# Optimization experiments

Measured on AMD Instinct MI355X. Metric: run time of the kernel, lower is better.

The kernel has to match this reference:

```python
"""Hybrid streaming-encoder block (DEPTH layers, chunk-causal).

Each layer (DeepNorm post-normalisation):
  proj = x @ W_in            one combined input projection, columns partitioned into
                             [ret q | ret k | ret v | ret gate | mla c_q | mla c_kv | mla k_rope]
  head group A: multi-scale retention (RetNet), chunkwise-recurrent form, rotary q/k,
                per-head GroupNorm, swish output gate
  head group B: multi-head latent attention (DeepSeek-V3): low-rank c_q / c_kv with RMSNorm,
                per-head up-projections, decoupled rotary key shared across heads,
                block-causal chunk mask, swept in 128-query blocks
  x = LN(alpha * x + concat(A, B) @ W_out)
  x = LN(alpha * x + relu(x @ W_up)^2 @ W_down)
Inputs:  x (BATCH, SEQ, D_MODEL) float32, positions (BATCH, SEQ) int32, per-layer weights
         stacked on a leading DEPTH axis.
Output:  (BATCH, SEQ, D_MODEL).
"""
import jax, jax.numpy as jnp
from jax import lax
import numpy as np

D_MODEL = 2048
BATCH = 4
SEQ = 4096
DEPTH = 1

CHUNK = 64
Q_BLOCK = 128
RET_HEADS = D_MODEL // 256
RET_DK = 128
RET_DV = 128
RET_QK = RET_HEADS * RET_DK
RET_WIDTH = RET_HEADS * RET_DV
MLA_HEADS = D_MODEL // 256
MLA_NOPE = 128
MLA_ROPE = 64
MLA_DV = 128
MLA_Q_RANK = 768
MLA_KV_RANK = 512
MLA_WIDTH = MLA_HEADS * MLA_DV
MIX_WIDTH = RET_WIDTH + MLA_WIDTH
IN_SIZES = (RET_QK, RET_QK, RET_WIDTH, RET_WIDTH, MLA_Q_RANK, MLA_KV_RANK, MLA_ROPE)
IN_WIDTH = RET_QK * 2 + RET_WIDTH * 2 + MLA_Q_RANK + MLA_KV_RANK + MLA_ROPE
D_FF = 4 * D_MODEL
ROPE_BASE = 10000.0
EPS = 1e-5
DEEPNORM_ALPHA = (2.0 * DEPTH) ** 0.25
DEEPNORM_BETA = (8.0 * DEPTH) ** -0.25


def _layer_norm(x, g, b):
    xf = x.astype(jnp.float32)
    mu = jnp.mean(xf, axis=-1, keepdims=True)
    var = jnp.mean(jnp.square(xf - mu), axis=-1, keepdims=True)
    return ((xf - mu) * lax.rsqrt(var + EPS) * g + b).astype(x.dtype)


def _rms_norm(x, g):
    xf = x.astype(jnp.float32)
    return (xf * lax.rsqrt(jnp.mean(jnp.square(xf), axis=-1, keepdims=True) + EPS) * g).astype(x.dtype)


def _rope(x, positions):
    d = x.shape[-1]
    inv = ROPE_BASE ** (-jnp.arange(0, d, 2, dtype=jnp.float32) / d)
    ang = positions.astype(jnp.float32)[..., None] * inv
    ang = ang.reshape(ang.shape[:2] + (1,) * (x.ndim - 3) + ang.shape[-1:])
    cos, sin = jnp.cos(ang), jnp.sin(ang)
    xf = x.astype(jnp.float32)
    x1, x2 = xf[..., : d // 2], xf[..., d // 2:]
    return jnp.concatenate([x1 * cos - x2 * sin, x1 * sin + x2 * cos], axis=-1).astype(x.dtype)


def _retention(q, k, v):
    """Chunk-causal multi-scale retention, chunkwise-recurrent form.
    D[n, m] = gamma_h^|n-m| if chunk(m) <= chunk(n) else 0.
    q, k: (B, S, H, dk); v: (B, S, H, dv) -> (B, S, H, dv)"""
    B, S, H, dk = q.shape
    dv = v.shape[-1]
    nc = S // CHUNK
    dt = q.dtype
    q = q.reshape(B, nc, CHUNK, H, dk).transpose(0, 3, 1, 2, 4)
    k = k.reshape(B, nc, CHUNK, H, dk).transpose(0, 3, 1, 2, 4) * (dk ** -0.5)
    v = v.reshape(B, nc, CHUNK, H, dv).transpose(0, 3, 1, 2, 4)
    log_g = jnp.log1p(-jnp.exp2(-5.0 - jnp.arange(H, dtype=jnp.float32)))
    idx = jnp.arange(CHUNK, dtype=jnp.float32)
    intra_decay = jnp.exp(log_g[:, None, None] * jnp.abs(idx[:, None] - idx[None, :])).astype(dt)
    k_decay = jnp.exp(log_g[:, None] * (CHUNK - 1 - idx)).astype(dt)
    q_decay = jnp.exp(log_g[:, None] * (idx + 1.0)).astype(dt)
    chunk_decay = jnp.exp(log_g * CHUNK).astype(dt)[:, None, None]
    scores = jnp.einsum('bhnid,bhnjd->bhnij', q, k) * intra_decay[:, None]
    intra = jnp.einsum('bhnij,bhnje->bhnie', scores, v)
    kv = jnp.einsum('bhnjd,bhnje->nbhde', k * k_decay[:, None, :, None], v)

    def step(state, kv_c):
        return chunk_decay * state + kv_c, state

    _, s_prev = lax.scan(step, jnp.zeros((B, H, dk, dv), kv.dtype), kv)
    cross = jnp.einsum('bhnid,nbhde->bhnie', q * q_decay[:, None, :, None], s_prev)
    return (intra + cross).transpose(0, 2, 3, 1, 4).reshape(B, S, H, dv)


def _mla(c_q, c_kv, k_r, positions, q_norm_g, w_uq, kv_norm_g, w_uk, w_uv):
    """Multi-head latent attention with decoupled rotary key, block-causal chunk mask.
    c_q: (B, S, Q_RANK); c_kv: (B, S, KV_RANK); k_r: (B, S, ROPE) -> (B, S, H*DV)"""
    B, S, _ = c_q.shape
    H = MLA_HEADS
    q = (_rms_norm(c_q, q_norm_g) @ w_uq).reshape(B, S, H, MLA_NOPE + MLA_ROPE)
    q_nope = q[..., :MLA_NOPE]
    q_rope = _rope(q[..., MLA_NOPE:], positions)
    ckv = _rms_norm(c_kv, kv_norm_g)
    k_nope = (ckv @ w_uk).reshape(B, S, H, MLA_NOPE)
    v = (ckv @ w_uv).reshape(B, S, H, MLA_DV)
    k_rope = _rope(k_r, positions)
    scale = (MLA_NOPE + MLA_ROPE) ** -0.5
    nqb = S // Q_BLOCK
    qn = q_nope.reshape(B, nqb, Q_BLOCK, H, MLA_NOPE).transpose(1, 0, 3, 2, 4)
    qr = q_rope.reshape(B, nqb, Q_BLOCK, H, MLA_ROPE).transpose(1, 0, 3, 2, 4)
    k_chunk = jnp.arange(S) // CHUNK

    def block(args):
        qn_b, qr_b, start = args
        s = (jnp.einsum('bhqd,bkhd->bhqk', qn_b, k_nope)
             + jnp.einsum('bhqd,bkd->bhqk', qr_b, k_rope)).astype(jnp.float32) * scale
        q_chunk = (start + jnp.arange(Q_BLOCK)) // CHUNK
        mask = k_chunk[None, :] <= q_chunk[:, None]
        p = jax.nn.softmax(jnp.where(mask, s, -jnp.inf), axis=-1).astype(v.dtype)
        return jnp.einsum('bhqk,bkhd->bqhd', p, v)

    out = lax.map(block, (qn, qr, jnp.arange(nqb, dtype=jnp.int32) * Q_BLOCK))
    return out.transpose(1, 0, 2, 3, 4).reshape(B, S, H * MLA_DV)


def setup_inputs(seed: int = 0) -> dict:
    key = jax.random.key(seed)
    ks = jax.random.split(key, 16)
    f32 = jnp.float32
    x = jax.random.normal(ks[0], (BATCH, SEQ, D_MODEL), f32)
    offset = jax.random.randint(ks[1], (BATCH, 1), 0, 1024, dtype=jnp.int32)
    positions = offset + jnp.arange(SEQ, dtype=jnp.int32)[None, :]
    col_scale = jnp.concatenate([
        jnp.ones((2 * RET_QK,), f32),
        jnp.full((RET_WIDTH,), DEEPNORM_BETA, f32),
        jnp.ones((IN_WIDTH - 2 * RET_QK - RET_WIDTH,), f32)])
    w_in = jax.random.normal(ks[2], (DEPTH, D_MODEL, IN_WIDTH), f32) * (D_MODEL ** -0.5) * col_scale
    q_norm_g = 1.0 + 0.02 * jax.random.normal(ks[3], (DEPTH, MLA_Q_RANK), f32)
    w_uq = jax.random.normal(ks[4], (DEPTH, MLA_Q_RANK, MLA_HEADS * (MLA_NOPE + MLA_ROPE)), f32) * (MLA_Q_RANK ** -0.5)
    kv_norm_g = 1.0 + 0.02 * jax.random.normal(ks[5], (DEPTH, MLA_KV_RANK), f32)
    w_uk = jax.random.normal(ks[6], (DEPTH, MLA_KV_RANK, MLA_HEADS * MLA_NOPE), f32) * (MLA_KV_RANK ** -0.5)
    w_uv = jax.random.normal(ks[7], (DEPTH, MLA_KV_RANK, MLA_HEADS * MLA_DV), f32) * (MLA_KV_RANK ** -0.5) * DEEPNORM_BETA
    ret_gn_g = 1.0 + 0.02 * jax.random.normal(ks[8], (DEPTH, RET_WIDTH), f32)
    w_out = jax.random.normal(ks[9], (DEPTH, MIX_WIDTH, D_MODEL), f32) * (MIX_WIDTH ** -0.5) * DEEPNORM_BETA
    ln1_g = 1.0 + 0.02 * jax.random.normal(ks[10], (DEPTH, D_MODEL), f32)
    ln1_b = 0.02 * jax.random.normal(ks[11], (DEPTH, D_MODEL), f32)
    w_up = jax.random.normal(ks[12], (DEPTH, D_MODEL, D_FF), f32) * (D_MODEL ** -0.5) * DEEPNORM_BETA
    w_down = jax.random.normal(ks[13], (DEPTH, D_FF, D_MODEL), f32) * (D_FF ** -0.5) * DEEPNORM_BETA
    ln2_g = 1.0 + 0.02 * jax.random.normal(ks[14], (DEPTH, D_MODEL), f32)
    ln2_b = 0.02 * jax.random.normal(ks[15], (DEPTH, D_MODEL), f32)
    return {'x': x, 'positions': positions, 'w_in': w_in, 'q_norm_g': q_norm_g, 'w_uq': w_uq,
            'kv_norm_g': kv_norm_g, 'w_uk': w_uk, 'w_uv': w_uv, 'ret_gn_g': ret_gn_g,
            'w_out': w_out, 'ln1_g': ln1_g, 'ln1_b': ln1_b, 'w_up': w_up, 'w_down': w_down,
            'ln2_g': ln2_g, 'ln2_b': ln2_b}


def reference(x, positions, w_in, q_norm_g, w_uq, kv_norm_g, w_uk, w_uv, ret_gn_g,
              w_out, ln1_g, ln1_b, w_up, w_down, ln2_g, ln2_b):
    B, S, _ = x.shape
    split_idx = [int(i) for i in np.cumsum(IN_SIZES)[:-1]]
    for l in range(DEPTH):
        proj = x @ w_in[l]
        rq, rk, rv, rg, cq, ckv, kr = jnp.split(proj, split_idx, axis=-1)
        rq = _rope(rq.reshape(B, S, RET_HEADS, RET_DK), positions)
        rk = _rope(rk.reshape(B, S, RET_HEADS, RET_DK), positions)
        ret = _retention(rq, rk, rv.reshape(B, S, RET_HEADS, RET_DV)).astype(jnp.float32)
        mu = jnp.mean(ret, axis=-1, keepdims=True)
        var = jnp.mean(jnp.square(ret - mu), axis=-1, keepdims=True)
        ret = ((ret - mu) * lax.rsqrt(var + EPS)).reshape(B, S, RET_WIDTH) * ret_gn_g[l]
        ret_out = (jax.nn.silu(rg.astype(jnp.float32)) * ret).astype(x.dtype)
        mla_out = _mla(cq, ckv, kr, positions, q_norm_g[l], w_uq[l], kv_norm_g[l], w_uk[l], w_uv[l])
        mix = jnp.concatenate([ret_out, mla_out], axis=-1) @ w_out[l]
        x = _layer_norm(DEEPNORM_ALPHA * x + mix, ln1_g[l], ln1_b[l])
        h = jnp.square(jax.nn.relu(x @ w_up[l])) @ w_down[l]
        x = _layer_norm(DEEPNORM_ALPHA * x + h, ln2_g[l], ln2_b[l])
    return x
```

## Files before the change

### kernel.hip

```cpp
#include <hip/hip_runtime.h>
#include <hip/hip_cooperative_groups.h>
#include <cstdio>
#include <cstdint>
namespace cg = cooperative_groups;

typedef unsigned short bf16_t;
typedef short bf16x8 __attribute__((ext_vector_type(8)));
typedef float f32x16 __attribute__((ext_vector_type(16)));
typedef float f32x4 __attribute__((ext_vector_type(4)));
typedef unsigned u32x4 __attribute__((ext_vector_type(4)));
typedef unsigned u32x2 __attribute__((ext_vector_type(2)));

constexpr int NB = 4, SEQ = 4096, T = NB * SEQ, DM = 2048;
constexpr int CH = 64, NCH = SEQ / CH;
constexpr int RH = 8, RD = 128;
constexpr int MH = 8, NOPE = 128, ROPE = 64, MDV = 128, QKD = NOPE + ROPE;
constexpr int QR = 768, KVR = 512;
constexpr int INW = 5440, INWP = 5632;
constexpr int DFF = 8192;
constexpr int C_RQ = 0, C_RK = 1024, C_RV = 2048, C_RG = 3072, C_CQ = 4096, C_CKV = 4864, C_KR = 5376;
constexpr float EPS = 1e-5f;
constexpr float ALPHA = 1.189207115002721f;
constexpr float MLA_SCALE_LOG2E = 0.07216878364870322f * 1.4426950408889634f;
constexpr float RK_SCALE = 0.08838834764831845f;

constexpr size_t MiB = 1u << 20;
constexpr size_t WS_WIN = 1 * MiB;
constexpr size_t WS_WUQ = 23 * MiB;
constexpr size_t WS_WUKV = 26 * MiB;
constexpr size_t WS_WOUT = 28 * MiB;
constexpr size_t WS_WUP = 36 * MiB;
constexpr size_t WS_WDN = 68 * MiB;
constexpr size_t WS_R128 = 100 * MiB;
constexpr size_t WS_R64 = 108 * MiB;
constexpr size_t WS_RINVQ = 112 * MiB;
constexpr size_t WS_RINVKV = 112 * MiB + 65536;
constexpr size_t WS_XB = 113 * MiB;
constexpr size_t WS_SP = 113 * MiB;
constexpr size_t WS_RQ = 177 * MiB, WS_RK = 209 * MiB, WS_RV = 241 * MiB, WS_RG = 273 * MiB;
constexpr size_t WS_MQ = 305 * MiB;
constexpr size_t WS_MKN = 353 * MiB;
constexpr size_t WS_KR = 385 * MiB;
constexpr size_t WS_MV = 387 * MiB;
constexpr size_t WS_CQ = 419 * MiB;
constexpr size_t WS_CKV = 443 * MiB;
constexpr size_t WS_MIX = 448 * MiB;
constexpr size_t WS_X1B = 448 * MiB;
constexpr size_t WS_HDN = 113 * MiB;
constexpr size_t WS_END = 512 * MiB;

constexpr int NTHREADS = 512;
constexpr int LDS_BYTES = 147456;

struct Params {
    const float* x; const int* pos; const float* w_in; const float* q_norm_g; const float* w_uq; const float* kv_norm_g;
    const float* w_uk; const float* w_uv; const float* ret_gn_g; const float* w_out; const float* ln1_g; const float* ln1_b;
    const float* w_up; const float* w_down; const float* ln2_g; const float* ln2_b;
    float* out; unsigned char* ws;
    int ph_lo, ph_hi;
};

__device__ __forceinline__ unsigned f2bf(float f) { unsigned u = __float_as_uint(f); return (u + 0x7fffu + ((u >> 16) & 1u)) >> 16; }
__device__ __forceinline__ float bf2f(unsigned v) { return __uint_as_float(v << 16); }
__device__ __forceinline__ unsigned pk2(float lo, float hi) { return f2bf(lo) | (f2bf(hi) << 16); }
__device__ __forceinline__ int crow(int r, int hi) { return (r & 3) + 8 * (r >> 2) + 4 * hi; }
__device__ __forceinline__ float wave_sum(float v) {
#pragma unroll
    for (int o = 1; o < 64; o <<= 1) v += __shfl_xor(v, o);
    return v;
}
__device__ __forceinline__ float wave_max(float v) {
#pragma unroll
    for (int o = 1; o < 64; o <<= 1) v = fmaxf(v, __shfl_xor(v, o));
    return v;
}

__device__ __forceinline__ int d128(int p) { return 64 * ((p >> 2) & 1) + 16 * (p >> 5) + 4 * ((p >> 3) & 3) + (p & 3); }
__device__ __forceinline__ int d64(int p) { return 32 * ((p >> 2) & 1) + 16 * (p >> 5) + 4 * ((p >> 3) & 3) + (p & 3); }
template <int MODE> __device__ __forceinline__ int src_col(int r) {
    if (MODE == 1) {
        if (r < C_RV) return (r & ~127) + d128(r & 127);
        if (r < C_KR) return r;
        if (r < INW) return C_KR + d64(r - C_KR);
        return -1;
    } else if (MODE == 2) {
        if (r < MH * NOPE) return (r >> 7) * QKD + (r & 127);
        const int rr = r - MH * NOPE; return (rr >> 6) * QKD + NOPE + d64(rr & 63);
    }
    return r;
// ... 50 lines not shown
        r64[i] = make_float2(cosf(ang), sinf(ang));
    }
}

namespace pg8 {
#define PG8_LAS __attribute__((address_space(3)))
constexpr int BM = 256, BK = 64, HALF = 128, HTB = HALF * BK * 2  , STAGE_BYTES = 8 * HTB, NXCD = 8, WGM = 8;

__host__ __device__ __forceinline__ int lds_byte(int r, int c) { const int st = (r >> 4) * 2 + (c >> 5), rr = r & 15, cc = c & 31, ob = rr * 64 + cc * 2; return st * 1024 + (ob ^ (((ob >> 9) & 1) << 5)); }
__host__ __device__ __forceinline__ void stage_rc(int b, int& R, int& C) { const int st = b / 1024, sb = b % 1024, swz = sb ^ (((sb >> 9) & 1) << 5); R = (st >> 1) * 16 + swz / 64; C = (st & 1) * 32 + (swz % 64) / 2; }
__host__ __device__ __forceinline__ int perm32(int rho) { const int n = rho >> 4, i = rho & 15; return 8 * (i >> 2) + 4 * n + (i & 3); }

struct Unit { int pm, pn; };
struct Gemm { const bf16_t* A; const bf16_t* Bt; int M, N, K; };

struct StaticOrder {
    int nM, nN, nwg, G, c;
    __host__ __device__ void init(int M, int N, int G_, int c_) { nM = M / BM; nN = N / BM; nwg = nM * nN; G = G_; c = c_; }
    __host__ __device__ bool next(int i, Unit& u) const {
        const long L = (long)i * G + c; if (L >= nwg) return false;
        int wgid = (int)L; { const int q = nwg / NXCD, r = nwg % NXCD, xcd = wgid % NXCD, off = wgid / NXCD; wgid = (xcd < r ? xcd * (q + 1) : r * (q + 1) + (xcd - r) * q) + off; }
        const int nig = WGM * nN, gid = wgid / nig, fm = gid * WGM, gsz = (nM - fm) < WGM ? (nM - fm) : WGM;
        u.pm = fm + ((wgid % nig) % gsz); u.pn = (wgid % nig) / gsz; return true;
    }
    __device__ __forceinline__ void a_ready(const Unit&) const {}
    __device__ __forceinline__ void done(const Unit&) const {}
};

__device__ __forceinline__ unsigned cvt_pk_bf16(float lo, float hi) { unsigned r; asm volatile("v_cvt_pk_bf16_f32 %0, %1, %2" : "=v"(r) : "v"(lo), "v"(hi)); return r; }
__device__ __forceinline__ u32x4 pack8(f32x4 v0, f32x4 v1) { u32x4 w; w.x = cvt_pk_bf16(v0[0], v0[1]); w.y = cvt_pk_bf16(v0[2], v0[3]); w.z = cvt_pk_bf16(v1[0], v1[1]); w.w = cvt_pk_bf16(v1[2], v1[3]); return w; }

struct EpiProj {
    static constexpr bool PERM = true, AFTER_DRAIN = false;
    unsigned char* ws;
    __device__ __forceinline__ void operator()(const f32x4 (&acc)[2][2][4][2], const Unit& u, int wr, int wc, int fr, int fq) const {
        const int row0 = u.pm * BM + wr * 64 + fr, pn = u.pn;
        if (pn < 8) {
            const float* r128 = (const float*)(ws + WS_R128);
            bf16_t* dst = (bf16_t*)(ws + (pn < 4 ? WS_RQ : WS_RK)) + (size_t)((pn & 3) * BM + wc * 32 + 8 * fq);
#pragma unroll
            for (int ai = 0; ai < 2; ++ai)
#pragma unroll
                for (int m = 0; m < 4; ++m) { const int row = row0 + ai * HALF + m * 16;
                    const float* tp = r128 + ((size_t)row * 64 + 16 * wc + 4 * fq) * 2; const f32x4 t0 = *(const f32x4*)tp, t1 = *(const f32x4*)(tp + 4);
                    const f32x4 c = {t0[0], t0[2], t1[0], t1[2]}, sn = {t0[1], t0[3], t1[1], t1[3]};
#pragma unroll
                    for (int bj = 0; bj < 2; ++bj) { const f32x4 x1 = acc[ai][bj][m][0], x2 = acc[ai][bj][m][1];
                        *(u32x4*)(dst + (size_t)row * 1024 + bj * HALF) = pack8(x1 * c - x2 * sn, x1 * sn + x2 * c); } }
        } else if (pn < 21) {
            size_t wo; int ld, cb;
            if (pn < 12) { wo = WS_RV; ld = 1024; cb = (pn - 8) * BM; } else if (pn < 16) { wo = WS_RG; ld = 1024; cb = (pn - 12) * BM; }
            else if (pn < 19) { wo = WS_CQ; ld = QR; cb = (pn - 16) * BM; } else { wo = WS_CKV; ld = KVR; cb = (pn - 19) * BM; }
            bf16_t* dst = (bf16_t*)(ws + wo) + cb + wc * 32 + 8 * fq;
#pragma unroll
            for (int ai = 0; ai < 2; ++ai)
#pragma unroll
                for (int m = 0; m < 4; ++m) { const int row = row0 + ai * HALF + m * 16;
#pragma unroll
                    for (int bj = 0; bj < 2; ++bj) *(u32x4*)(dst + (size_t)row * ld + bj * HALF) = pack8(acc[ai][bj][m][0], acc[ai][bj][m][1]); }
        } else if (wc < 2) {
            const float* r64 = (const float*)(ws + WS_R64); bf16_t* kr = (bf16_t*)(ws + WS_KR);
#pragma unroll
            for (int ai = 0; ai < 2; ++ai)
#pragma unroll
                for (int m = 0; m < 4; ++m) { const int row = row0 + ai * HALF + m * 16;
                    const float* tp = r64 + ((size_t)row * 32 + 16 * wc + 4 * fq) * 2; const f32x4 t0 = *(const f32x4*)tp, t1 = *(const f32x4*)(tp + 4);
                    const f32x4 c = {t0[0], t0[2], t1[0], t1[2]}, sn = {t0[1], t0[3], t1[1], t1[3]};
                    const f32x4 x1 = acc[ai][0][m][0], x2 = acc[ai][0][m][1];
                    *(u32x4*)(kr + (size_t)row * 64 + wc * 32 + 8 * fq) = pack8(x1 * c - x2 * sn, x1 * sn + x2 * c); }
        }
    }
};
struct EpiQ {
    static constexpr bool PERM = true, AFTER_DRAIN = false;
    bf16_t* mq; const float* rinv; const float* r64;
    __device__ __forceinline__ void operator()(const f32x4 (&acc)[2][2][4][2], const Unit& u, int wr, int wc, int fr, int fq) const {
        const int row0 = u.pm * BM + wr * 64 + fr, pn = u.pn;
        bf16_t* dst = mq + (size_t)(pn * BM + wc * 32 + 8 * fq);
#pragma unroll
        for (int ai = 0; ai < 2; ++ai)
#pragma unroll
            for (int m = 0; m < 4; ++m) { const int row = row0 + ai * HALF + m * 16; const float s = rinv[row];
                if (pn < 4) {
#pragma unroll
                    for (int bj = 0; bj < 2; ++bj) *(u32x4*)(dst + (size_t)row * (MH * QKD) + bj * HALF) = pack8(acc[ai][bj][m][0] * s, acc[ai][bj][m][1] * s);
                } else {
                    const float* tp = r64 + ((size_t)row * 32 + 16 * (wc & 1) + 4 * fq) * 2; const f32x4 t0 = *(const f32x4*)tp, t1 = *(const f32x4*)(tp + 4);
                    const f32x4 c = {t0[0], t0[2], t1[0], t1[2]}, sn = {t0[1], t0[3], t1[1], t1[3]};
#pragma unroll
                    for (int bj = 0; bj < 2; ++bj) { const f32x4 x1 = acc[ai][bj][m][0] * s, x2 = acc[ai][bj][m][1] * s;
                        *(u32x4*)(dst + (size_t)row * (MH * QKD) + bj * HALF) = pack8(x1 * c - x2 * sn, x1 * sn + x2 * c); }
                } }
    }
};
struct EpiKV {
    static constexpr bool PERM = true, AFTER_DRAIN = false;
    unsigned char* ws; const float* rinv;
    __device__ __forceinline__ void operator()(const f32x4 (&acc)[2][2][4][2], const Unit& u, int wr, int wc, int fr, int fq) const {
        const int row0 = u.pm * BM + wr * 64 + fr, pn = u.pn;
        bf16_t* dst = (bf16_t*)(ws + (pn < 4 ? WS_MKN : WS_MV)) + (size_t)((pn & 3) * BM + wc * 32 + 8 * fq);
#pragma unroll
        for (int ai = 0; ai < 2; ++ai)
#pragma unroll
            for (int m = 0; m < 4; ++m) { const int row = row0 + ai * HALF + m * 16; const float s = rinv[row];
#pragma unroll
                for (int bj = 0; bj < 2; ++bj) *(u32x4*)(dst + (size_t)row * 1024 + bj * HALF) = pack8(acc[ai][bj][m][0] * s, acc[ai][bj][m][1] * s); }
    }
};
struct EpiResF32 {
    static constexpr bool PERM = false, AFTER_DRAIN = false;
    const float* base; float* y;
    __device__ __forceinline__ void operator()(const f32x4 (&acc)[2][2][4][2], const Unit& u, int wr, int wc, int fr, int fq) const {
        const int row0 = u.pm * BM + wr * 64 + fr, col0 = u.pn * BM + wc * 32 + 4 * fq;
#pragma unroll
        for (int ai = 0; ai < 2; ++ai)
#pragma unroll
            for (int m = 0; m < 4; ++m) { const size_t off = (size_t)(row0 + ai * HALF + m * 16) * DM + col0;
#pragma unroll
                for (int bj = 0; bj < 2; ++bj)
#pragma unroll
                    for (int n = 0; n < 2; ++n) { const f32x4 b = *(const f32x4*)(base + off + bj * HALF + n * 16); *(f32x4*)(y + off + bj * HALF + n * 16) = b * ALPHA + acc[ai][bj][m][n]; } }
    }
};
struct EpiRelu2 {
    static constexpr bool PERM = true, AFTER_DRAIN = false;
    bf16_t* h;
    __device__ __forceinline__ void operator()(const f32x4 (&acc)[2][2][4][2], const Unit& u, int wr, int wc, int fr, int fq) const {
        const int row0 = u.pm * BM + wr * 64 + fr;
        bf16_t* dst = h + (size_t)(u.pn * BM + wc * 32 + 8 * fq);
        const f32x4 z = {0.f, 0.f, 0.f, 0.f};
#pragma unroll
        for (int ai = 0; ai < 2; ++ai)
#pragma unroll
            for (int m = 0; m < 4; ++m) { const int row = row0 + ai * HALF + m * 16;
#pragma unroll
                for (int bj = 0; bj < 2; ++bj) { const f32x4 a = __builtin_elementwise_max(acc[ai][bj][m][0], z), b = __builtin_elementwise_max(acc[ai][bj][m][1], z);
                    *(u32x4*)(dst + (size_t)row * DFF + bj * HALF) = pack8(a * a, b * b); } }
    }
};

template <class Epi, class Sched, bool ALIGN_EPI = false, bool SP2 = false>
__device__ __forceinline__ void gemm_phase(PG8_LAS unsigned char* lds, const Gemm g, const Sched& S, const Epi& E) {
    const int tid = threadIdx.x, wid = __builtin_amdgcn_readfirstlane(tid >> 6), lane = tid & 63, wr = wid >> 2, wc = wid & 3, fr = lane & 15, fq = lane >> 4;
    const int K = g.K, nt = K / BK;
    unsigned voffA[2], voffB[2];
#pragma unroll
    for (int i = 0; i < 2; ++i) { int R, C; stage_rc(tid * 16 + i * 8192, R, C); const int Rb = Epi::PERM ? ((R & ~31) + perm32(R & 31)) : R;
        voffA[i] = (unsigned)(R * K + C) * 2u; voffB[i] = (unsigned)(Rb * K + C) * 2u; }
    const size_t kstep = (size_t)(BK * 2);
    const size_t hstep = (size_t)HALF * K * 2;
    const size_t tstep = 2 * hstep;
    const unsigned ldsw = (unsigned)wid * 1024u;
    const int aoff = lds_byte(wr * 64 + fr, fq * 8), boff = lds_byte(wc * 32 + fr, fq * 8);
#define PG8_SA(b, h) (((b) * 2 + (h)) * HTB)
#define PG8_SB(b, h) ((4 + (b) * 2 + (h)) * HTB)
#define PG8_STAGE(bufoff, gbase, voff) do { _Pragma("unroll") for (int _i = 0; _i < 2; ++_i) \
        __builtin_amdgcn_global_load_lds((const unsigned*)((const char*)(gbase) + (voff)[_i]), (PG8_LAS unsigned*)(lds + (bufoff) + ldsw + _i * 8192), 16, 0, 0); } while (0)
// ... 50 lines not shown
            PG8_WAIT_V(8); PG8_WAIT_L(0); PG8_BAR; PG8_MMA(0, 0, At, B0); PG8_MMA(0, 1, At, B1); PG8_BAR; PG8_SCHED;
            PG8_LDA(At, 1, 1); PG8_STAGE(PG8_SB(1, 0), b3, voffB); PG8_STAGE(PG8_SB(1, 1), b3 + hstep, voffB); PG8_STAGE(PG8_SA(1, 0), a3, voffA);
            PG8_WAIT_V(8); PG8_WAIT_L(0); PG8_BAR; PG8_MMA(1, 0, At, B0); PG8_MMA(1, 1, At, B1); PG8_BAR; PG8_SCHED;
            } else {
            PG8_LDB(B0, 0, 0); PG8_SCHED; PG8_LDA(At, 0, 0); PG8_STAGE(PG8_SA(1, 1), a1 + hstep, voffA);
            PG8_WAIT_L(8); PG8_BAR; PG8_WAIT_L(0); PG8_MMA(0, 0, At, B0); PG8_BAR; PG8_SCHED;
            PG8_LDB(B1, 0, 1); PG8_STAGE(PG8_SB(0, 0), b2, voffB);
            PG8_BAR; PG8_WAIT_L(0); PG8_MMA(0, 1, At, B1); PG8_BAR;
            PG8_LDA(At, 0, 1); PG8_STAGE(PG8_SA(0, 0), a2, voffA);
            PG8_BAR; PG8_WAIT_L(0); PG8_MMA(1, 0, At, B0); PG8_BAR; PG8_SCHED;
            PG8_STAGE(PG8_SB(0, 1), b2 + hstep, voffB);
            PG8_WAIT_V(6); PG8_BAR; PG8_MMA(1, 1, At, B1); PG8_BAR;
            PG8_LDB(B0, 1, 0); PG8_SCHED; PG8_LDA(At, 1, 0); PG8_STAGE(PG8_SA(0, 1), a2 + hstep, voffA);
            PG8_WAIT_L(8); PG8_BAR; PG8_WAIT_L(0); PG8_MMA(0, 0, At, B0); PG8_BAR; PG8_SCHED;
            PG8_LDB(B1, 1, 1); PG8_STAGE(PG8_SB(1, 0), b3, voffB);
            PG8_BAR; PG8_WAIT_L(0); PG8_MMA(0, 1, At, B1); PG8_BAR;
            PG8_LDA(At, 1, 1); PG8_STAGE(PG8_SA(1, 0), a3, voffA);
            PG8_BAR; PG8_WAIT_L(0); PG8_MMA(1, 0, At, B0); PG8_BAR; PG8_SCHED;
            PG8_STAGE(PG8_SB(1, 1), b3 + hstep, voffB);
            PG8_WAIT_V(6); PG8_BAR; PG8_MMA(1, 1, At, B1); PG8_BAR;
            }
        }
        if constexpr (ALIGN_EPI) { if (wr == 0) PG8_BAR; }
        if constexpr (!Epi::AFTER_DRAIN) { E(acc, cur, wr, wc, fr, fq); S.done(cur); }
        if (!has_next) break;
#pragma unroll
        for (int a = 0; a < 2; ++a)
#pragma unroll
            for (int b = 0; b < 2; ++b)
#pragma unroll
                for (int m = 0; m < 4; ++m)
#pragma unroll
                    for (int n = 0; n < 2; ++n) acc[a][b][m][n] = (f32x4){0.f, 0.f, 0.f, 0.f};
        cur = nxt; cA = nA; cB = nB; ++ui;
        if constexpr (ALIGN_EPI) { if (wr == 1) PG8_BAR; }
    }
    PG8_WAIT_V(0);
    if constexpr (!ALIGN_EPI) { if (wr == 0) PG8_BAR; }
    PG8_BAR;
    if constexpr (Epi::AFTER_DRAIN) { E.fused(acc, cur, wr, wc, fr, fq, lds, wid, lane); S.done(cur); }
#undef PG8_SA
#undef PG8_SB
#undef PG8_STAGE
#undef PG8_LDA
#undef PG8_LDB
#undef PG8_MMA
#undef PG8_WAIT_V
#undef PG8_WAIT_L
#undef PG8_BAR
#undef PG8_SCHED
}
}

__device__ __forceinline__ void phase_rinv(const Params& p) {
    const int lane = threadIdx.x & 63, gw = blockIdx.x * 8 + (threadIdx.x >> 6), ngw = gridDim.x * 8;
    const bf16_t* cq = (const bf16_t*)(p.ws + WS_CQ); const bf16_t* ckv = (const bf16_t*)(p.ws + WS_CKV);
    float* rq = (float*)(p.ws + WS_RINVQ); float* rkv = (float*)(p.ws + WS_RINVKV);
    for (int row = gw; row < T; row += ngw) {
        float s = 0.f;
        for (int c = lane; c < QR; c += 64) { const float v = bf2f(cq[(size_t)row * QR + c]); s += v * v; }
        s = wave_sum(s);
        float s2 = 0.f;
        for (int c = lane; c < KVR; c += 64) { const float v = bf2f(ckv[(size_t)row * KVR + c]); s2 += v * v; }
        s2 = wave_sum(s2);
        if (lane == 0) { rq[row] = 1.0f / sqrtf(s / (float)QR + EPS); rkv[row] = 1.0f / sqrtf(s2 / (float)KVR + EPS); }
    }
}

namespace ret {
typedef __attribute__((address_space(3))) unsigned char* lptr;
typedef short s16x4 __attribute__((ext_vector_type(4)));
typedef float f32x2_t __attribute__((ext_vector_type(2))); typedef __bf16 bf16x2_t __attribute__((ext_vector_type(2)));
__device__ __forceinline__ unsigned cvtpk_s(float lo, float hi) { f32x2_t v = {lo, hi}; bf16x2_t b = __builtin_convertvector(v, bf16x2_t); return __builtin_bit_cast(unsigned, b); }
__device__ __forceinline__ s16x4 vtr(lptr p) { return __builtin_bit_cast(s16x4, __builtin_amdgcn_ds_read_tr16_b64_v4i16((__attribute__((address_space(3))) s16x4*)p)); }
__device__ __forceinline__ bf16x8 cat8(s16x4 lo, s16x4 hi) { return (bf16x8){lo[0], lo[1], lo[2], lo[3], hi[0], hi[1], hi[2], hi[3]}; }
__device__ __forceinline__ u32x4 scale8(u32x4 w, float s) {
    u32x4 o;
    o.x = cvtpk_s(bf2f(w.x & 0xffffu) * s, bf2f(w.x >> 16) * s); o.y = cvtpk_s(bf2f(w.y & 0xffffu) * s, bf2f(w.y >> 16) * s);
    o.z = cvtpk_s(bf2f(w.z & 0xffffu) * s, bf2f(w.z >> 16) * s); o.w = cvtpk_s(bf2f(w.w & 0xffffu) * s, bf2f(w.w >> 16) * s); return o;
}
__device__ __forceinline__ float logg(int h) { return log1pf(-exp2f(-5.0f - (float)h)); }

constexpr int KT_RS = 320, VT_RS = 192, KT_OFF = 0, VT_OFF = 64 * KT_RS, SPT_OFF = VT_OFF + 64 * VT_RS, SPT_RS = 256, SCAN_LDS = SPT_OFF + 64 * SPT_RS;
__device__ __forceinline__ void scan_item(lptr lds, const bf16_t* RK, const bf16_t* RV, bf16_t* SP, int bh, int eh) {
    const int tid = threadIdx.x, wid = __builtin_amdgcn_readfirstlane(tid >> 6), lane = tid & 63, r32 = lane & 31, hi = lane >> 5;
    const int g1 = (lane >> 4) & 1, q = (lane & 15) >> 2, pq = lane & 3;
    const int b = bh / RH, h = bh % RH, eb2 = wid >> 2, db = wid & 3;
    const float lg = logg(h), cd = expf(64.f * lg);
    const int kr0 = tid >> 4, kc = tid & 15, vr = tid >> 3, vc = tid & 7;
    const float dk0 = expf(lg * (float)(63 - kr0)), dk1 = expf(lg * (float)(63 - (kr0 + 32)));
    const bf16_t* kg = RK + ((size_t)b * SEQ + kr0) * 1024 + h * 128 + kc * 8;
    const bf16_t* vg = RV + ((size_t)b * SEQ + vr) * 1024 + h * 128 + eh * 64 + vc * 8;
    lptr kw = lds + KT_OFF + kr0 * KT_RS + kc * 16, vw = lds + VT_OFF + vr * VT_RS + vc * 16;
    lptr ar = lds + VT_OFF + (8 * hi + q) * VT_RS + (32 * eb2 + 16 * g1 + 4 * pq) * 2;
    lptr br = lds + KT_OFF + (8 * hi + q) * KT_RS + (32 * db + 16 * g1 + 4 * pq) * 2;
    f32x16 acc;
#pragma unroll
    for (int r = 0; r < 16; ++r) acc[r] = 0.f;
    u32x4 k0 = *(const u32x4*)kg, k1 = *(const u32x4*)(kg + 32 * 1024), v0 = *(const u32x4*)vg;
    __syncthreads();
    *(__attribute__((address_space(3))) u32x4*)kw = scale8(k0, dk0); *(__attribute__((address_space(3))) u32x4*)(kw + 32 * KT_RS) = scale8(k1, dk1); *(__attribute__((address_space(3))) u32x4*)vw = v0;
    k0 = *(const u32x4*)(kg + 64 * 1024); k1 = *(const u32x4*)(kg + 96 * 1024); v0 = *(const u32x4*)(vg + 64 * 1024);
    __syncthreads();
    bf16_t* spg = SP + ((size_t)bh * NCH * 128 + eh * 64) * 128;
    for (int n = 0; n < NCH; ++n) {
#pragma unroll
        for (int r = 0; r < 16; ++r) *(__attribute__((address_space(3))) bf16_t*)(lds + SPT_OFF + (32 * eb2 + crow(r, hi)) * SPT_RS + (32 * db + r32) * 2) = (bf16_t)f2bf(acc[r]);
#pragma unroll
        for (int r = 0; r < 16; ++r) acc[r] *= cd;
#pragma unroll
        for (int ks = 0; ks < 4; ++ks) {
            const bf16x8 a = cat8(vtr(ar + (16 * ks) * VT_RS), vtr(ar + (16 * ks + 4) * VT_RS));
            const bf16x8 bq = cat8(vtr(br + (16 * ks) * KT_RS), vtr(br + (16 * ks + 4) * KT_RS));
            acc = __builtin_amdgcn_mfma_f32_32x32x16_bf16(a, bq, acc, 0, 0, 0);
        }
        __syncthreads();
        { bf16_t* dst = spg + (size_t)n * 128 * 128;
#pragma unroll
          for (int i = 0; i < 2; ++i) { const int c = tid + 512 * i, e = c >> 4, ch = c & 15;
              *(u32x4*)(dst + (size_t)e * 128 + ch * 8) = *(const __attribute__((address_space(3))) u32x4*)(lds + SPT_OFF + e * SPT_RS + ch * 16); } }
        if (n + 1 < NCH) {
// ... 192 lines not shown
                s16x4 lo[4], hh[4];
#pragma unroll
                for (int ks = 0; ks < 4; ++ks) { lo[ks] = vtr(vv + v_rd_off(d0, ks, 0)); hh[ks] = vtr(vv + v_rd_off(d0, ks, 1)); }
#define ATT_VF(k) (bf16x8){lo[k][0], lo[k][1], lo[k][2], lo[k][3], hh[k][0], hh[k][1], hh[k][2], hh[k][3]}
                o[d0] = __builtin_amdgcn_mfma_f32_32x32x16_bf16(pa0, ATT_VF(0), o[d0], 0, 0, 0);
                o[d0] = __builtin_amdgcn_mfma_f32_32x32x16_bf16(pa1, ATT_VF(1), o[d0], 0, 0, 0);
                o[d0] = __builtin_amdgcn_mfma_f32_32x32x16_bf16(pa2, ATT_VF(2), o[d0], 0, 0, 0);
                o[d0] = __builtin_amdgcn_mfma_f32_32x32x16_bf16(pa3, ATT_VF(3), o[d0], 0, 0, 0);
#undef ATT_VF
            }
        }
        asm volatile("s_waitcnt vmcnt(0) lgkmcnt(0)" ::: "memory"); __builtin_amdgcn_s_barrier(); asm volatile("" ::: "memory");
    }
#undef ATT_STAGE
    if (hi == 0) scr[32 + r32] = l_reg;
    asm volatile("s_waitcnt lgkmcnt(0)" ::: "memory");
    bf16_t* Ow = MIX + (tb + (size_t)qb * 256 + wid * 32) * DM + 1024 + h * 128;
#pragma unroll
    for (int r = 0; r < 16; ++r) { const int orow = crow(r, hi); const float rl = __builtin_amdgcn_rcpf(scr[32 + orow]);
#pragma unroll
        for (int d0 = 0; d0 < 4; ++d0) { const float v = o[d0][r] * rl; const float vn = __shfl_xor(v, 1);
            if ((r32 & 1) == 0) *(unsigned*)(Ow + (size_t)orow * DM + d0 * 32 + r32) = cvtpk(v, vn); } }
    asm volatile("s_waitcnt lgkmcnt(0)" ::: "memory");
}

__device__ __forceinline__ void attn_phase(lptr lds, const bf16_t* MQ, const bf16_t* MKN, const bf16_t* KR, const bf16_t* MV, bf16_t* MIX) {
    const int G = gridDim.x, bx = blockIdx.x, vcu = (G % 8 == 0) ? (bx % 8) * (G / 8) + bx / 8 : bx;
    for (int u = vcu; u < NB * MH * 8; u += G) {
        const int bh = u >> 3, s = u & 7;
        attn_unit(lds, MQ, MKN, KR, MV, MIX, bh / MH, bh % MH, 15 - s);
        attn_unit(lds, MQ, MKN, KR, MV, MIX, bh / MH, bh % MH, s);
    }
}
}

__device__ __forceinline__ void phase_ln(float* y, const float* g, const float* bta, bf16_t* yb) {
    const int lane = threadIdx.x & 63, gw = blockIdx.x * 8 + (threadIdx.x >> 6), ngw = gridDim.x * 8;
    for (int row = gw; row < T; row += ngw) {
        f32x4* yr = (f32x4*)(y + (size_t)row * DM) + lane;
        f32x4 v[8]; float s = 0.f;
#pragma unroll
        for (int j = 0; j < 8; ++j) { v[j] = yr[64 * j]; s += (v[j].x + v[j].y) + (v[j].z + v[j].w); }
        const float mean = wave_sum(s) * (1.f / DM); float s2 = 0.f;
#pragma unroll
        for (int j = 0; j < 8; ++j) { v[j] = v[j] - mean; s2 += (v[j].x * v[j].x + v[j].y * v[j].y) + (v[j].z * v[j].z + v[j].w * v[j].w); }
        const float rstd = 1.0f / sqrtf(wave_sum(s2) * (1.f / DM) + EPS);
#pragma unroll
        for (int j = 0; j < 8; ++j) { const int c = 4 * lane + 256 * j; const f32x4 gg = *(const f32x4*)(g + c), bb = *(const f32x4*)(bta + c);
            const f32x4 o = v[j] * rstd * gg + bb; yr[64 * j] = o;
            if (yb) { u32x2 w; w.x = pk2(o.x, o.y); w.y = pk2(o.z, o.w); *(u32x2*)(yb + (size_t)row * DM + c) = w; } }
    }
}

__global__ void __launch_bounds__(NTHREADS, 2) mk_fwd(Params p) {
    extern __shared__ __attribute__((aligned(16))) unsigned char lds[];
    cg::grid_group grid = cg::this_grid();
    unsigned char* ws = p.ws;
#define IN(k) (p.ph_lo <= (k) && (k) < p.ph_hi)
#define SEAM(k) do { if (IN(k) && IN((k) + 1)) grid.sync(); } while (0)
    if (IN(0)) phase_prep(p, lds);
    SEAM(0);
    if (IN(1)) { pg8::Gemm g{(const bf16_t*)(ws + WS_XB), (const bf16_t*)(ws + WS_WIN), T, INWP, DM}; pg8::StaticOrder S; S.init(T, INWP, gridDim.x, blockIdx.x);
        pg8::EpiProj e{ws};
        pg8::gemm_phase<pg8::EpiProj, pg8::StaticOrder, true, true>((PG8_LAS unsigned char*)lds, g, S, e); }
    SEAM(1);
    if (IN(2)) phase_rinv(p);
    SEAM(2);
    if (IN(3)) {
        for (int it = blockIdx.x; it < NB * RH * 2; it += gridDim.x) ret::scan_item((ret::lptr)lds, (const bf16_t*)(ws + WS_RK), (const bf16_t*)(ws + WS_RV), (bf16_t*)(ws + WS_SP), it >> 1, it & 1);
        __syncthreads();
        { pg8::Gemm g{(const bf16_t*)(ws + WS_CQ), (const bf16_t*)(ws + WS_WUQ), T, MH * QKD, QR}; pg8::StaticOrder S; S.init(T, MH * QKD, gridDim.x, gridDim.x - 1 - blockIdx.x);
          pg8::EpiQ e{(bf16_t*)(ws + WS_MQ), (const float*)(ws + WS_RINVQ), (const float*)(ws + WS_R64)};
          pg8::gemm_phase<pg8::EpiQ, pg8::StaticOrder, true, true>((PG8_LAS unsigned char*)lds, g, S, e); }
        { pg8::Gemm g{(const bf16_t*)(ws + WS_CKV), (const bf16_t*)(ws + WS_WUKV), T, 2048, KVR}; pg8::StaticOrder S; S.init(T, 2048, gridDim.x, blockIdx.x);
          pg8::EpiKV e{ws, (const float*)(ws + WS_RINVKV)};
          pg8::gemm_phase<pg8::EpiKV, pg8::StaticOrder, true, true>((PG8_LAS unsigned char*)lds, g, S, e); }
        __syncthreads();
    }
    SEAM(3);
    if (IN(4)) {
        attn::attn_phase((attn::lptr)lds, (const bf16_t*)(ws + WS_MQ), (const bf16_t*)(ws + WS_MKN), (const bf16_t*)(ws + WS_KR), (const bf16_t*)(ws + WS_MV), (bf16_t*)(ws + WS_MIX)); }
    SEAM(4);
    if (IN(5)) { for (int it = blockIdx.x; it < NB * RH * NCH; it += gridDim.x)
            ret::out_item((ret::lptr)lds, (const bf16_t*)(ws + WS_RQ), (const bf16_t*)(ws + WS_RK), (const bf16_t*)(ws + WS_RV), (const bf16_t*)(ws + WS_RG), (const bf16_t*)(ws + WS_SP), p.ret_gn_g, (bf16_t*)(ws + WS_MIX), it); }
    SEAM(5);
    if (IN(6)) { pg8::Gemm g{(const bf16_t*)(ws + WS_MIX), (const bf16_t*)(ws + WS_WOUT), T, DM, DM}; pg8::StaticOrder S; S.init(T, DM, gridDim.x, blockIdx.x);
        pg8::EpiResF32 e{p.x, p.out};
        pg8::gemm_phase<pg8::EpiResF32, pg8::StaticOrder, true, true>((PG8_LAS unsigned char*)lds, g, S, e); }
    SEAM(6);
    if (IN(7)) phase_ln(p.out, p.ln1_g, p.ln1_b, (bf16_t*)(ws + WS_X1B));
    SEAM(7);
    if (IN(8)) { pg8::Gemm g{(const bf16_t*)(ws + WS_X1B), (const bf16_t*)(ws + WS_WUP), T, DFF, DM}; pg8::StaticOrder S; S.init(T, DFF, gridDim.x, blockIdx.x);
        pg8::EpiRelu2 e{(bf16_t*)(ws + WS_HDN)};
        pg8::gemm_phase<pg8::EpiRelu2, pg8::StaticOrder, true, true>((PG8_LAS unsigned char*)lds, g, S, e); }
    SEAM(8);
    if (IN(9)) { pg8::Gemm g{(const bf16_t*)(ws + WS_HDN), (const bf16_t*)(ws + WS_WDN), T, DM, DFF}; pg8::StaticOrder S; S.init(T, DM, gridDim.x, blockIdx.x);
        pg8::EpiResF32 e{p.out, p.out};
        pg8::gemm_phase<pg8::EpiResF32, pg8::StaticOrder, true, true>((PG8_LAS unsigned char*)lds, g, S, e); }
    SEAM(9);
    if (IN(10)) phase_ln(p.out, p.ln2_g, p.ln2_b, nullptr);
#undef IN
#undef SEAM
}

extern "C" void kernel_launch(void* const* d_in, const int* in_sizes, int n_in, void* d_out, int out_size, void* d_ws, size_t ws_size, hipStream_t stream) {
    static int grid = 0;
    if (grid == 0) {
        if (n_in != 16 || in_sizes[0] != T * DM || out_size != T * DM || ws_size < WS_END) {
            fprintf(stderr, "kernel_launch: unexpected shapes n_in %d in0 %d out %d ws %zu\n", n_in, n_in > 0 ? in_sizes[0] : -1, out_size, ws_size); grid = -1; return; }
        int dev = 0, cus = 0, per_cu = 0;
        hipGetDevice(&dev); hipDeviceGetAttribute(&cus, hipDeviceAttributeMultiprocessorCount, dev);
        hipFuncSetAttribute((const void*)mk_fwd, hipFuncAttributeMaxDynamicSharedMemorySize, LDS_BYTES);
        hipOccupancyMaxActiveBlocksPerMultiprocessor(&per_cu, (const void*)mk_fwd, NTHREADS, LDS_BYTES);
        if (per_cu < 1) { fprintf(stderr, "kernel_launch: occupancy query says %d blocks per CU\n", per_cu); per_cu = 1; }
        (void)hipGetLastError();
        grid = cus;
    }
    if (grid < 0) return;
    Params p{};
    p.x = (const float*)d_in[0]; p.pos = (const int*)d_in[1]; p.w_in = (const float*)d_in[2]; p.q_norm_g = (const float*)d_in[3];
    p.w_uq = (const float*)d_in[4]; p.kv_norm_g = (const float*)d_in[5]; p.w_uk = (const float*)d_in[6]; p.w_uv = (const float*)d_in[7];
    p.ret_gn_g = (const float*)d_in[8]; p.w_out = (const float*)d_in[9]; p.ln1_g = (const float*)d_in[10]; p.ln1_b = (const float*)d_in[11];
    p.w_up = (const float*)d_in[12]; p.w_down = (const float*)d_in[13]; p.ln2_g = (const float*)d_in[14]; p.ln2_b = (const float*)d_in[15];
    p.out = (float*)d_out; p.ws = (unsigned char*)d_ws; p.ph_lo = 0; p.ph_hi = 11;
    void* args[] = {&p};
    hipError_t e = hipLaunchCooperativeKernel((const void*)mk_fwd, dim3(grid), dim3(NTHREADS), args, LDS_BYTES, stream);
    if (e != hipSuccess) fprintf(stderr, "cooperative launch failed: %s (grid %d)\n", hipGetErrorString(e), grid);
}
```

Baseline: 2.379 ms.

## Fuse RMS row stats into projection epilogue, add XCD-hierarchical grid barrier, double grid

The projection GEMM epilogue now writes per-tile partial sums of squares for the c_q and c_kv columns. The up-projection epilogues reduce these partials into the RMS scale, which removes the separate rinv phase and one grid-wide sync. The cooperative-groups grid.sync is replaced by a custom two-level barrier: blocks first meet within their XCD, then across XCDs, using atomic counters in a workspace region that is zeroed by a memset before each launch. The grid is also raised from one block per CU to the occupancy-reported count, which adds concurrency but costs an extra memset and risks contention in the hand-written barrier.

```diff
diff --git a/kernel.hip b/kernel.hip
--- a/kernel.hip
+++ b/kernel.hip
@@ -33,8 +33,7 @@
 constexpr size_t WS_WDN = 68 * MiB;
 constexpr size_t WS_R128 = 100 * MiB;
 constexpr size_t WS_R64 = 108 * MiB;
-constexpr size_t WS_RINVQ = 112 * MiB;
-constexpr size_t WS_RINVKV = 112 * MiB + 65536;
+constexpr size_t WS_SSQ = 460 * MiB;
 constexpr size_t WS_XB = 113 * MiB;
 constexpr size_t WS_SP = 113 * MiB;
 constexpr size_t WS_RQ = 177 * MiB, WS_RK = 209 * MiB, WS_RV = 241 * MiB, WS_RG = 273 * MiB;
@@ -191,12 +190,21 @@
             if (pn < 12) { wo = WS_RV; ld = 1024; cb = (pn - 8) * BM; } else if (pn < 16) { wo = WS_RG; ld = 1024; cb = (pn - 12) * BM; }
             else if (pn < 19) { wo = WS_CQ; ld = QR; cb = (pn - 16) * BM; } else { wo = WS_CKV; ld = KVR; cb = (pn - 19) * BM; }
             bf16_t* dst = (bf16_t*)(ws + wo) + cb + wc * 32 + 8 * fq;
+            float* ssq = (float*)(ws + WS_SSQ);
 #pragma unroll
             for (int ai = 0; ai < 2; ++ai)
 #pragma unroll
                 for (int m = 0; m < 4; ++m) { const int row = row0 + ai * HALF + m * 16;
 #pragma unroll
-                    for (int bj = 0; bj < 2; ++bj) *(u32x4*)(dst + (size_t)row * ld + bj * HALF) = pack8(acc[ai][bj][m][0], acc[ai][bj][m][1]); }
+                    for (int bj = 0; bj < 2; ++bj) *(u32x4*)(dst + (size_t)row * ld + bj * HALF) = pack8(acc[ai][bj][m][0], acc[ai][bj][m][1]);
+                    if (pn >= 16) {
+                        float sq = 0.f;
+#pragma unroll
+                        for (int bj = 0; bj < 2; ++bj)
+#pragma unroll
+                            for (int n = 0; n < 2; ++n) { const f32x4 v = acc[ai][bj][m][n]; sq += (v[0] * v[0] + v[1] * v[1]) + (v[2] * v[2] + v[3] * v[3]); }
+                        sq += __shfl_xor(sq, 16); sq += __shfl_xor(sq, 32);
+                        if (fq == 0) ssq[(size_t)row * 20 + (pn - 16) * 4 + wc] = sq; } }
         } else if (wc < 2) {
             const float* r64 = (const float*)(ws + WS_R64); bf16_t* kr = (bf16_t*)(ws + WS_KR);
 #pragma unroll
@@ -219,7 +227,9 @@
 #pragma unroll
         for (int ai = 0; ai < 2; ++ai)
 #pragma unroll
-            for (int m = 0; m < 4; ++m) { const int row = row0 + ai * HALF + m * 16; const float s = rinv[row];
+            for (int m = 0; m < 4; ++m) { const int row = row0 + ai * HALF + m * 16;
+                const f32x4 s0 = *(const f32x4*)(rinv + (size_t)row * 20), s1 = *(const f32x4*)(rinv + (size_t)row * 20 + 4), s2 = *(const f32x4*)(rinv + (size_t)row * 20 + 8);
+                const float s = 1.0f / sqrtf((((s0[0] + s0[1]) + (s0[2] + s0[3])) + ((s1[0] + s1[1]) + (s1[2] + s1[3])) + ((s2[0] + s2[1]) + (s2[2] + s2[3]))) * (1.f / (float)QR) + EPS);
                 if (pn < 4) {
 #pragma unroll
                     for (int bj = 0; bj < 2; ++bj) *(u32x4*)(dst + (size_t)row * (MH * QKD) + bj * HALF) = pack8(acc[ai][bj][m][0] * s, acc[ai][bj][m][1] * s);
@@ -241,7 +251,9 @@
 #pragma unroll
         for (int ai = 0; ai < 2; ++ai)
 #pragma unroll
-            for (int m = 0; m < 4; ++m) { const int row = row0 + ai * HALF + m * 16; const float s = rinv[row];
+            for (int m = 0; m < 4; ++m) { const int row = row0 + ai * HALF + m * 16;
+                const f32x4 s0 = *(const f32x4*)(rinv + (size_t)row * 20 + 12), s1 = *(const f32x4*)(rinv + (size_t)row * 20 + 16);
+                const float s = 1.0f / sqrtf((((s0[0] + s0[1]) + (s0[2] + s0[3])) + ((s1[0] + s1[1]) + (s1[2] + s1[3]))) * (1.f / (float)KVR) + EPS);
 #pragma unroll
                 for (int bj = 0; bj < 2; ++bj) *(u32x4*)(dst + (size_t)row * 1024 + bj * HALF) = pack8(acc[ai][bj][m][0] * s, acc[ai][bj][m][1] * s); }
     }
@@ -398,21 +410,6 @@
 }
 }
 
-__device__ __forceinline__ void phase_rinv(const Params& p) {
-    const int lane = threadIdx.x & 63, gw = blockIdx.x * 8 + (threadIdx.x >> 6), ngw = gridDim.x * 8;
-    const bf16_t* cq = (const bf16_t*)(p.ws + WS_CQ); const bf16_t* ckv = (const bf16_t*)(p.ws + WS_CKV);
-    float* rq = (float*)(p.ws + WS_RINVQ); float* rkv = (float*)(p.ws + WS_RINVKV);
-    for (int row = gw; row < T; row += ngw) {
-        float s = 0.f;
-        for (int c = lane; c < QR; c += 64) { const float v = bf2f(cq[(size_t)row * QR + c]); s += v * v; }
-        s = wave_sum(s);
-        float s2 = 0.f;
-        for (int c = lane; c < KVR; c += 64) { const float v = bf2f(ckv[(size_t)row * KVR + c]); s2 += v * v; }
-        s2 = wave_sum(s2);
-        if (lane == 0) { rq[row] = 1.0f / sqrtf(s / (float)QR + EPS); rkv[row] = 1.0f / sqrtf(s2 / (float)KVR + EPS); }
-    }
-}
-
 namespace ret {
 typedef __attribute__((address_space(3))) unsigned char* lptr;
 typedef short s16x4 __attribute__((ext_vector_type(4)));
@@ -711,28 +708,94 @@
     }
 }
 
+
+#define LAS __attribute__((address_space(3)))
+#define XB_TMO      128
+#define XB_XCNT(j)  (256  + 64 * (j))
+#define XB_XSUB(j)  (1280 + 64 * (j))
+#define XB_XGEN(j)  (2304 + 64 * (j))
+#define XB_TOP      3328
+#define XB_TOPGEN   3392
+#define XCD_BAR_WORDS 3456
+#define XB_SPIN_CAP (1u << 22)
+__device__ __forceinline__ unsigned xb_ld(unsigned* p)              { return __hip_atomic_load(p, __ATOMIC_RELAXED, __HIP_MEMORY_SCOPE_AGENT); }
+__device__ __forceinline__ unsigned xb_add(unsigned* p, unsigned v) { return __hip_atomic_fetch_add(p, v, __ATOMIC_RELAXED, __HIP_MEMORY_SCOPE_AGENT); }
+__device__ __forceinline__ unsigned xb_xcc_id() { return (unsigned)__builtin_amdgcn_s_getreg((3 << 11) | 20) & 0xFu; }
+#define XB_SPIN(cond, bar) do { unsigned _sp = 0; while (cond) { __builtin_amdgcn_s_sleep(1); \
+    if ((++_sp & 255u) == 0u) { if (xb_ld(&(bar)[XB_TMO])) break; if (_sp > XB_SPIN_CAP) { atomicAdd(&(bar)[XB_TMO], 1u); break; } } } } while (0)
+struct XcdBarrier { unsigned* bar; unsigned x; volatile LAS unsigned* st; };
+__device__ __forceinline__ XcdBarrier xcd_barrier_post(unsigned* bar, volatile LAS unsigned* st) {
+    XcdBarrier b; b.bar = bar; b.x = xb_xcc_id(); b.st = st;
+    if (threadIdx.x == 0) (void)xb_add(&bar[XB_XCNT(b.x)], 1u);
+    return b;
+}
+__device__ __forceinline__ void xcd_barrier_complete(unsigned* bar, unsigned x, unsigned& nloc, unsigned& nx) {
+    const unsigned G = gridDim.x * gridDim.y * gridDim.z;
+    unsigned sum, cnt, mine, sp = 0u;
+    for (;;) {
+        sum = 0u; cnt = 0u; mine = 0u;
+#pragma unroll
+        for (unsigned j = 0; j < 16; ++j) { const unsigned c = xb_ld(&bar[XB_XCNT(j)]); sum += c; cnt += (c > 0u) ? 1u : 0u; mine = (j == x) ? c : mine; }
+        if (sum == G) break;
+        __builtin_amdgcn_s_sleep(1);
+        if ((++sp & 255u) == 0u) { if (xb_ld(&bar[XB_TMO])) break; if (sp > XB_SPIN_CAP) { atomicAdd(&bar[XB_TMO], 1u); break; } }
+    }
+    nloc = mine > 0u ? mine : 1u; nx = cnt > 0u ? cnt : 1u;
+}
+__device__ __forceinline__ void xcd_barrier(const XcdBarrier& b) {
+    asm volatile("s_waitcnt vmcnt(0)" ::: "memory");
+    __syncthreads();
+    if (threadIdx.x == 0) {
+        unsigned* bar = b.bar;
+        __builtin_amdgcn_s_waitcnt(0);
+        unsigned nloc = b.st[0], nx = b.st[1];
+        if (nloc == 0u) { xcd_barrier_complete(bar, b.x, nloc, nx); b.st[0] = nloc; b.st[1] = nx; }
+        const unsigned old = xb_add(&bar[XB_XSUB(b.x)], 1u);
+        const unsigned gen = old / nloc;
+        if (old + 1u == (gen + 1u) * nloc) {
+            __builtin_amdgcn_fence(__ATOMIC_RELEASE, "agent");
+            asm volatile("s_waitcnt vmcnt(0)" ::: "memory");
+            const unsigned og = xb_add(&bar[XB_TOP], 1u);
+            const unsigned tg = og / nx;
+            if (og + 1u == (tg + 1u) * nx) xb_add(&bar[XB_TOPGEN], 1u);
+            else XB_SPIN(xb_ld(&bar[XB_TOPGEN]) == tg, bar);
+            __builtin_amdgcn_fence(__ATOMIC_ACQUIRE, "agent");
+            xb_add(&bar[XB_XGEN(b.x)], 1u);
+            asm volatile("s_waitcnt vmcnt(0)" ::: "memory");
+        } else {
+            XB_SPIN(xb_ld(&bar[XB_XGEN(b.x)]) == gen, bar);
+            __builtin_amdgcn_fence(__ATOMIC_ACQUIRE, "agent");
+            asm volatile("s_waitcnt vmcnt(0)" ::: "memory");
+        }
+    }
+    __syncthreads();
+}
+constexpr int LDS_MISC_OFF = 147456 - 256;
+constexpr size_t WS_BAR = 65536;
+
 __global__ void __launch_bounds__(NTHREADS, 2) mk_fwd(Params p) {
     extern __shared__ __attribute__((aligned(16))) unsigned char lds[];
-    cg::grid_group grid = cg::this_grid();
     unsigned char* ws = p.ws;
+    volatile LAS unsigned* misc = (volatile LAS unsigned*)((LAS unsigned char*)lds + LDS_MISC_OFF);
+    if (threadIdx.x < 64) misc[threadIdx.x] = 0u;
+    __syncthreads();
+    const XcdBarrier bar = xcd_barrier_post((unsigned*)(ws + WS_BAR), misc);
 #define IN(k) (p.ph_lo <= (k) && (k) < p.ph_hi)
-#define SEAM(k) do { if (IN(k) && IN((k) + 1)) grid.sync(); } while (0)
+#define SEAM(k) do { if (IN(k) && IN((k) + 1)) xcd_barrier(bar); } while (0)
     if (IN(0)) phase_prep(p, lds);
     SEAM(0);
     if (IN(1)) { pg8::Gemm g{(const bf16_t*)(ws + WS_XB), (const bf16_t*)(ws + WS_WIN), T, INWP, DM}; pg8::StaticOrder S; S.init(T, INWP, gridDim.x, blockIdx.x);
         pg8::EpiProj e{ws};
         pg8::gemm_phase<pg8::EpiProj, pg8::StaticOrder, true, true>((PG8_LAS unsigned char*)lds, g, S, e); }
     SEAM(1);
-    if (IN(2)) phase_rinv(p);
-    SEAM(2);
     if (IN(3)) {
         for (int it = blockIdx.x; it < NB * RH * 2; it += gridDim.x) ret::scan_item((ret::lptr)lds, (const bf16_t*)(ws + WS_RK), (const bf16_t*)(ws + WS_RV), (bf16_t*)(ws + WS_SP), it >> 1, it & 1);
         __syncthreads();
         { pg8::Gemm g{(const bf16_t*)(ws + WS_CQ), (const bf16_t*)(ws + WS_WUQ), T, MH * QKD, QR}; pg8::StaticOrder S; S.init(T, MH * QKD, gridDim.x, gridDim.x - 1 - blockIdx.x);
-          pg8::EpiQ e{(bf16_t*)(ws + WS_MQ), (const float*)(ws + WS_RINVQ), (const float*)(ws + WS_R64)};
+          pg8::EpiQ e{(bf16_t*)(ws + WS_MQ), (const float*)(ws + WS_SSQ), (const float*)(ws + WS_R64)};
           pg8::gemm_phase<pg8::EpiQ, pg8::StaticOrder, true, true>((PG8_LAS unsigned char*)lds, g, S, e); }
         { pg8::Gemm g{(const bf16_t*)(ws + WS_CKV), (const bf16_t*)(ws + WS_WUKV), T, 2048, KVR}; pg8::StaticOrder S; S.init(T, 2048, gridDim.x, blockIdx.x);
-          pg8::EpiKV e{ws, (const float*)(ws + WS_RINVKV)};
+          pg8::EpiKV e{ws, (const float*)(ws + WS_SSQ)};
           pg8::gemm_phase<pg8::EpiKV, pg8::StaticOrder, true, true>((PG8_LAS unsigned char*)lds, g, S, e); }
         __syncthreads();
     }
@@ -773,7 +836,7 @@
         hipOccupancyMaxActiveBlocksPerMultiprocessor(&per_cu, (const void*)mk_fwd, NTHREADS, LDS_BYTES);
         if (per_cu < 1) { fprintf(stderr, "kernel_launch: occupancy query says %d blocks per CU\n", per_cu); per_cu = 1; }
         (void)hipGetLastError();
-        grid = cus;
+        grid = cus * per_cu;
     }
     if (grid < 0) return;
     Params p{};
@@ -782,6 +845,7 @@
     p.ret_gn_g = (const float*)d_in[8]; p.w_out = (const float*)d_in[9]; p.ln1_g = (const float*)d_in[10]; p.ln1_b = (const float*)d_in[11];
     p.w_up = (const float*)d_in[12]; p.w_down = (const float*)d_in[13]; p.ln2_g = (const float*)d_in[14]; p.ln2_b = (const float*)d_in[15];
     p.out = (float*)d_out; p.ws = (unsigned char*)d_ws; p.ph_lo = 0; p.ph_hi = 11;
+    if (hipMemsetAsync((char*)d_ws, 0, 1 * MiB, stream) != hipSuccess) { fprintf(stderr, "kernel_launch: memset of the control words failed\n"); return; }
     void* args[] = {&p};
     hipError_t e = hipLaunchCooperativeKernel((const void*)mk_fwd, dim3(grid), dim3(NTHREADS), args, LDS_BYTES, stream);
     if (e != hipSuccess) fprintf(stderr, "cooperative launch failed: %s (grid %d)\n", hipGetErrorString(e), grid);
```

Result: faster. 2.079 ms (-12.6%).
